# Performance work log

Hardware: AMD Instinct MI355X
Metric: run time of the kernel (lower is better)

The kernel has to match this reference:

```python
"""Two layers of a hybrid diffusion / flow-matching trunk with parallel head groups, run for a context pass and for a denoising step that share the same weights.

Each layer has three pre-RMSNorm sub-layers, all adaLN-modulated (shift, scale, gate from SiLU(cond) @ w_mod + b_mod):
  1) half-step SwiGLU FFN (residual weight 1/2),
  2) token mixing with parallel head groups: one combined input projection whose columns are split among
     A) differential attention (4 heads, two 64-d q/k maps per head, 128-d values, learned lambda, per-head RMSNorm),
     B) short gated convolution (256 channels, y = B * conv3(C * h), centred depthwise width-3),
     C) chunked spatial-gating MLP (4 groups x 64 channels, u * (W_s v + b), 128x128 position mixing per group, bidirectional),
     outputs concatenated into one output projection,
  3) half-step SwiGLU FFN (residual weight 1/2).
A final RMSNorm closes the trunk.

Context tokens (no position) are modulated by c_ctx and read only context tokens. Latent tokens (grid of width GRID_W,
2-D axial rotary on attention q/k) are modulated by c; their attention queries use ONE softmax per map over
[cached context keys ; latent keys]; convolution and chunk-MLP see the latent sequence alone.

Inputs:
  x_prompt (BATCH, SEQ, D_MODEL)              context tokens of group (i)
  x_sample (DEC_BATCH, DEC_SEQ, D_MODEL)      noisy latent tokens of group (ii)
  cache_k  (DEC_BATCH, DEPTH, ATTN_HEADS, PAST_LEN, 2*ATTN_DH)  cached context keys [k1|k2] per layer
  cache_v  (DEC_BATCH, DEPTH, ATTN_HEADS, PAST_LEN, 2*ATTN_DH)  cached context values per layer
  c        (DEC_BATCH, D_MODEL)               conditioning vectors of the denoising requests
  c_ctx    (D_MODEL,)                         learned conditioning vector for context tokens
  weights stacked over DEPTH.
Outputs (tuple): (y_prompt (BATCH, SEQ, D_MODEL), y_sample (DEC_BATCH, DEC_SEQ, D_MODEL),
  new_k (BATCH, DEPTH, ATTN_HEADS, SEQ, 2*ATTN_DH), new_v (BATCH, DEPTH, ATTN_HEADS, SEQ, 2*ATTN_DH))
"""
import math
import jax, jax.numpy as jnp
from jax import lax

D_MODEL = 1024
BATCH = 16
SEQ = 256
DEPTH = 2
DEC_BATCH = 8
DEC_SEQ = 1024
PAST_LEN = 256

GRID_W = 64
MIX_WIDTH = D_MODEL
ATTN_HEADS = 4
ATTN_DH = 64
ATTN_WIDTH = ATTN_HEADS * 2 * ATTN_DH
CONV_CH = MIX_WIDTH // 4
CHUNK = 128
CHUNK_GROUPS = 4
CHUNK_CH = MIX_WIDTH // 4
CHUNK_GDIM = CHUNK_CH // CHUNK_GROUPS
D_FF = 2816
N_MOD = 9
Q_BLOCK = 128
ROPE_BASE = 10000.0
ROPE_FREQS = ATTN_DH // 4
QKV_W = ATTN_HEADS * 2 * ATTN_DH
IN_SPLITS = (QKV_W, 2 * QKV_W, 3 * QKV_W,
             3 * QKV_W + CONV_CH, 3 * QKV_W + 2 * CONV_CH, 3 * QKV_W + 3 * CONV_CH,
             3 * QKV_W + 3 * CONV_CH + CHUNK_CH)
IN_WIDTH = 3 * QKV_W + 3 * CONV_CH + 2 * CHUNK_CH


def rms_norm(x, g, eps=1e-6):
    xf = x.astype(jnp.float32)
    y = xf * lax.rsqrt(jnp.mean(xf * xf, axis=-1, keepdims=True) + eps)
    return (y * g.astype(jnp.float32)).astype(x.dtype)


def swiglu(h, w_gu, w_d):
    g, u = jnp.split(h @ w_gu, 2, axis=-1)
    return (jax.nn.silu(g) * u) @ w_d


def axial_rope_tables(n_tokens):
    n_rows = n_tokens // GRID_W
    row = jnp.repeat(jnp.arange(n_rows, dtype=jnp.float32), GRID_W)
    col = jnp.tile(jnp.arange(GRID_W, dtype=jnp.float32), n_rows)
    inv = ROPE_BASE ** (-jnp.arange(ROPE_FREQS, dtype=jnp.float32) / ROPE_FREQS)
    ang = jnp.concatenate([row[:, None] * inv, col[:, None] * inv], axis=-1)
    return jnp.cos(ang), jnp.sin(ang)


def apply_rope(x, cos, sin):
    cos = cos[:, None, :].astype(x.dtype)
    sin = sin[:, None, :].astype(x.dtype)
    x1, x2 = jnp.split(x, 2, axis=-1)
    return jnp.concatenate([x1 * cos - x2 * sin, x2 * cos + x1 * sin], axis=-1)


def diff_attention(q, k, v, lam):
    B, H, Sq = q.shape[:3]
    nb = Sq // Q_BLOCK
    qb = q.reshape(B, H, nb, Q_BLOCK, 2, ATTN_DH).transpose(2, 0, 1, 3, 4, 5)
    scale = ATTN_DH ** -0.5

    def one_block(q_blk):
        s = jnp.einsum('bhqmd,bhkmd->bhmqk', q_blk, k).astype(jnp.float32) * scale
        p = jax.nn.softmax(s, axis=-1)
        a = p[:, :, 0] - lam * p[:, :, 1]
        return jnp.einsum('bhqk,bhkd->bhqd', a.astype(v.dtype), v)

    o = lax.map(one_block, qb)
    return o.transpose(1, 2, 0, 3, 4).reshape(B, H, Sq, 2 * ATTN_DH)


def token_mixers(h, p, layer_idx, rope, ctx_kv):
    B, S, _ = h.shape
    z = h @ p['w_in']
    q, k, v, gb, gc, hc, u, vc = jnp.split(z, IN_SPLITS, axis=-1)

    q = q.reshape(B, S, ATTN_HEADS, 2, ATTN_DH).transpose(0, 2, 1, 3, 4)
    k = k.reshape(B, S, ATTN_HEADS, 2, ATTN_DH).transpose(0, 2, 1, 3, 4)
    v = v.reshape(B, S, ATTN_HEADS, 2 * ATTN_DH).transpose(0, 2, 1, 3)
    if rope is None:
        keys, vals = k, v
        new_kv = (k.reshape(B, ATTN_HEADS, S, 2 * ATTN_DH), v)
    else:
        cos, sin = rope
        q = apply_rope(q, cos, sin)
        k = apply_rope(k, cos, sin)
        ck, cv = ctx_kv
        P = ck.shape[2]
        keys = jnp.concatenate([ck.reshape(B, ATTN_HEADS, P, 2, ATTN_DH).astype(k.dtype), k], axis=2)
        vals = jnp.concatenate([cv.astype(v.dtype), v], axis=2)
        new_kv = None
    lam_p = p['attn_lam'].astype(jnp.float32)
    lam_init = 0.8 - 0.6 * math.exp(-0.3 * layer_idx)
    lam = jnp.exp(jnp.sum(lam_p[0] * lam_p[1])) - jnp.exp(jnp.sum(lam_p[2] * lam_p[3])) + lam_init
    o = diff_attention(q, keys, vals, lam)
    o = rms_norm(o, p['attn_subln_g'][:, None, :]) * (1.0 - lam_init)
    y_attn = o.transpose(0, 2, 1, 3).reshape(B, S, ATTN_WIDTH)

    xc = gc * hc
    xp = jnp.pad(xc, ((0, 0), (1, 1), (0, 0)))
    w = p['conv_w']
    y_conv = gb * (w[0] * xp[:, :-2] + w[1] * xp[:, 1:-1] + w[2] * xp[:, 2:])

    nck = S // CHUNK
    vr = vc.reshape(B, nck, CHUNK, CHUNK_GROUPS, CHUNK_GDIM)
    sp = jnp.einsum('gpq,bnqgc->bnpgc', p['chunk_ws'], vr) + p['chunk_b'].T[None, None, :, :, None]
    y_chunk = u * sp.reshape(B, S, CHUNK_CH)

    y = jnp.concatenate([y_attn, y_conv, y_chunk], axis=-1) @ p['w_out']
    return y, new_kv


def trunk_layer(x, cond, p, layer_idx, rope, ctx_kv):
    m = jax.nn.silu(cond) @ p['w_mod'] + p['b_mod']
    sh1, sc1, g1, sh2, sc2, g2, sh3, sc3, g3 = jnp.split(m[:, None, :], N_MOD, axis=-1)
    h = rms_norm(x, p['norm_g'][0]) * (1.0 + sc1) + sh1
    x = x + 0.5 * g1 * swiglu(h, p['ffn1_w_gu'], p['ffn1_w_d'])
    h = rms_norm(x, p['norm_g'][1]) * (1.0 + sc2) + sh2
    y, new_kv = token_mixers(h, p, layer_idx, rope, ctx_kv)
    x = x + g2 * y
    h = rms_norm(x, p['norm_g'][2]) * (1.0 + sc3) + sh3
    x = x + 0.5 * g3 * swiglu(h, p['ffn2_w_gu'], p['ffn2_w_d'])
    return x, new_kv


def setup_inputs(seed: int = 0) -> dict:
    key = jax.random.key(seed)
    ks = jax.random.split(key, 24)
    f32 = jnp.float32

    def nrm(k, shape, scale):
        return jax.random.normal(k, shape, f32) * scale

    D, F = D_MODEL, D_FF
    return {
        "x_prompt": nrm(ks[0], (BATCH, SEQ, D), 1.0),
        "x_sample": nrm(ks[1], (DEC_BATCH, DEC_SEQ, D), 1.0),
        "cache_k": nrm(ks[2], (DEC_BATCH, DEPTH, ATTN_HEADS, PAST_LEN, 2 * ATTN_DH), 1.0),
        "cache_v": nrm(ks[3], (DEC_BATCH, DEPTH, ATTN_HEADS, PAST_LEN, 2 * ATTN_DH), 1.0),
        "c": nrm(ks[4], (DEC_BATCH, D), 1.0),
        "c_ctx": nrm(ks[5], (D,), 1.0),
        "w_mod": nrm(ks[6], (DEPTH, D, N_MOD * D), 0.5 * D ** -0.5),
        "b_mod": nrm(ks[7], (DEPTH, N_MOD * D), 0.02),
        "norm_g": 1.0 + nrm(ks[8], (DEPTH, 3, D), 0.02),
        "ffn1_w_gu": nrm(ks[9], (DEPTH, D, 2 * F), D ** -0.5),
        "ffn1_w_d": nrm(ks[10], (DEPTH, F, D), F ** -0.5),
        "ffn2_w_gu": nrm(ks[11], (DEPTH, D, 2 * F), D ** -0.5),
        "ffn2_w_d": nrm(ks[12], (DEPTH, F, D), F ** -0.5),
        "w_in": nrm(ks[13], (DEPTH, D, IN_WIDTH), D ** -0.5),
        "w_out": nrm(ks[14], (DEPTH, MIX_WIDTH, D), MIX_WIDTH ** -0.5),
        "attn_lam": nrm(ks[15], (DEPTH, 4, ATTN_DH), 0.1),
        "attn_subln_g": 1.0 + nrm(ks[16], (DEPTH, ATTN_HEADS, 2 * ATTN_DH), 0.02),
        "conv_w": nrm(ks[17], (DEPTH, 3, CONV_CH), 3 ** -0.5),
        "chunk_ws": nrm(ks[18], (DEPTH, CHUNK_GROUPS, CHUNK, CHUNK), CHUNK ** -0.5),
        "chunk_b": 1.0 + nrm(ks[19], (DEPTH, CHUNK_GROUPS, CHUNK), 0.1),
        "final_norm_g": 1.0 + nrm(ks[20], (D,), 0.02),
    }


def reference(x_prompt, x_sample, cache_k, cache_v, c, c_ctx, w_mod, b_mod, norm_g,
              ffn1_w_gu, ffn1_w_d, ffn2_w_gu, ffn2_w_d, w_in, w_out, attn_lam,
              attn_subln_g, conv_w, chunk_ws, chunk_b, final_norm_g):
    def layer_params(l):
        return dict(w_mod=w_mod[l], b_mod=b_mod[l], norm_g=norm_g[l],
                    ffn1_w_gu=ffn1_w_gu[l], ffn1_w_d=ffn1_w_d[l],
                    ffn2_w_gu=ffn2_w_gu[l], ffn2_w_d=ffn2_w_d[l],
                    w_in=w_in[l], w_out=w_out[l], attn_lam=attn_lam[l],
                    attn_subln_g=attn_subln_g[l], conv_w=conv_w[l],
                    chunk_ws=chunk_ws[l], chunk_b=chunk_b[l])

    xp = x_prompt
    ks_list, vs_list = [], []
    cond_ctx = c_ctx[None, :]
    for l in range(DEPTH):
        xp, (k_l, v_l) = trunk_layer(xp, cond_ctx, layer_params(l), l, None, None)
        ks_list.append(k_l)
        vs_list.append(v_l)
    y_prompt = rms_norm(xp, final_norm_g)
    new_k = jnp.stack(ks_list, axis=1)
    new_v = jnp.stack(vs_list, axis=1)

    xs = x_sample
    rope = axial_rope_tables(xs.shape[1])
    for l in range(DEPTH):
        xs, _ = trunk_layer(xs, c, layer_params(l), l, rope, (cache_k[:, l], cache_v[:, l]))
    y_sample = rms_norm(xs, final_norm_g)

    return (y_prompt, y_sample, new_k, new_v)
```

## Files before the change

### kernel.hip

```cpp
#include <hip/hip_runtime.h>
#include <hip/hip_cooperative_groups.h>
#include <cstdio>
#include <cstdint>
namespace cg = cooperative_groups;
namespace pg8 {
#define PG8_LAS __attribute__((address_space(3)))
typedef unsigned short bf16_t;
typedef short bf16x8 __attribute__((ext_vector_type(8)));
typedef float f32x4 __attribute__((ext_vector_type(4)));
typedef unsigned u32x4 __attribute__((ext_vector_type(4)));
constexpr int BM = 256, BK = 64, HALF = 128, HTB = HALF * BK * 2  , STAGE_BYTES = 8 * HTB, NXCD = 8, WGM = 8;

__host__ __device__ __forceinline__ int lds_byte(int r, int c) { const int st = (r >> 4) * 2 + (c >> 5), rr = r & 15, cc = c & 31, ob = rr * 64 + cc * 2; return st * 1024 + (ob ^ (((ob >> 9) & 1) << 5)); }
__host__ __device__ __forceinline__ void stage_rc(int b, int& R, int& C) { const int st = b / 1024, sb = b % 1024, swz = sb ^ (((sb >> 9) & 1) << 5); R = (st >> 1) * 16 + swz / 64; C = (st & 1) * 32 + (swz % 64) / 2; }
__host__ __device__ __forceinline__ int perm32(int rho) { const int n = rho >> 4, i = rho & 15; return 8 * (i >> 2) + 4 * n + (i & 3); }

struct Unit { int pm, pn; };
struct Gemm { const bf16_t* A; const bf16_t* Bt; int M, N, K; };

struct StaticOrder {
    int nM, nN, nwg, G, c;
    __host__ __device__ void init(int M, int N, int G_, int c_) { nM = M / BM; nN = N / BM; nwg = nM * nN; G = G_; c = c_; }
    __host__ __device__ void initmn(int nM_, int nN_, int G_, int c_) { nM = nM_; nN = nN_; nwg = nM * nN; G = G_; c = c_; }
    __host__ __device__ bool next(int i, Unit& u) const {
        const long L = (long)i * G + c; if (L >= nwg) return false;
        int wgid = (int)L; { const int q = nwg / NXCD, r = nwg % NXCD, xcd = wgid % NXCD, off = wgid / NXCD; wgid = (xcd < r ? xcd * (q + 1) : r * (q + 1) + (xcd - r) * q) + off; }
        const int nig = WGM * nN, gid = wgid / nig, fm = gid * WGM, gsz = (nM - fm) < WGM ? (nM - fm) : WGM;
        u.pm = fm + ((wgid % nig) % gsz); u.pn = (wgid % nig) / gsz; return true;
    }
    __device__ __forceinline__ void a_ready(const Unit&) const {}
    __device__ __forceinline__ void done(const Unit&) const {}
};

__device__ __forceinline__ unsigned cvt_pk_bf16(float lo, float hi) { unsigned r; asm volatile("v_cvt_pk_bf16_f32 %0, %1, %2" : "=v"(r) : "v"(lo), "v"(hi)); return r; }
typedef float f32x2 __attribute__((ext_vector_type(2)));
template <class Epi, class Sched, bool ALIGN_EPI = false, bool SP2 = false, int MB = 4>
__device__ __forceinline__ void gemm_phase(PG8_LAS unsigned char* lds, const Gemm g, const Sched& S, const Epi& E, int tid) {
    asm volatile("" : "+v"(tid));
    const int wid = __builtin_amdgcn_readfirstlane(tid >> 6), lane = tid & 63, wr = wid >> 2, wc = wid & 3, fr = lane & 15, fq = lane >> 4;
    const int K = g.K, nt = K / BK;
    unsigned voffA[2], voffB[2];
#pragma unroll
    for (int i = 0; i < 2; ++i) { int R, C; stage_rc(tid * 16 + i * 8192, R, C); const int Rb = Epi::PERM ? ((R & ~31) + perm32(R & 31)) : R;
        const int Ra = MB == 4 ? R : R - 16 * (R >> 6);
        voffA[i] = (unsigned)(Ra * K + C) * 2u; voffB[i] = (unsigned)(Rb * K + C) * 2u; }
    const size_t kstep = (size_t)(BK * 2);
    const size_t hstep = (size_t)HALF * K * 2;
    const size_t tstep = 2 * hstep;
    const size_t hstepA = (size_t)(32 * MB) * K * 2, tstepA = 2 * hstepA;
    const unsigned ldsw = (unsigned)wid * 1024u;
    const int aoff = lds_byte(wr * 64 + fr, fq * 8), boff = lds_byte(wc * 32 + fr, fq * 8);
#define PG8_SA(b, h) (((b) * 2 + (h)) * HTB)
#define PG8_SB(b, h) ((4 + (b) * 2 + (h)) * HTB)
#define PG8_STAGE(bufoff, gbase, voff) do { _Pragma("unroll") for (int _i = 0; _i < 2; ++_i) \
        __builtin_amdgcn_global_load_lds((const unsigned*)((const char*)(gbase) + (voff)[_i]), (PG8_LAS unsigned*)(lds + (bufoff) + ldsw + _i * 8192), 16, 0, 0); } while (0)
#define PG8_LDA(dst, b, h) do { _Pragma("unroll") for (int m = 0; m < MB; ++m) _Pragma("unroll") for (int k = 0; k < 2; ++k) dst[m][k] = *(const PG8_LAS bf16x8*)(lds + PG8_SA(b, h) + aoff + m * 2048 + k * 1024); } while (0)
#define PG8_LDB(dst, b, h) do { _Pragma("unroll") for (int n = 0; n < 2; ++n) _Pragma("unroll") for (int k = 0; k < 2; ++k) dst[n][k] = *(const PG8_LAS bf16x8*)(lds + PG8_SB(b, h) + boff + n * 2048 + k * 1024); } while (0)
#define PG8_MMA(ai, bj, At, Bt) do { __builtin_amdgcn_s_setprio(1); _Pragma("unroll") for (int m = 0; m < MB; ++m) _Pragma("unroll") for (int n = 0; n < 2; ++n) _Pragma("unroll") for (int k = 0; k < 2; ++k) \
        acc[ai][bj][m][n] = __builtin_amdgcn_mfma_f32_16x16x32_bf16(Bt[n][k], At[m][k], acc[ai][bj][m][n], 0, 0, 0); __builtin_amdgcn_s_setprio(0); } while (0)
#define PG8_WAIT_V(n) asm volatile("s_waitcnt vmcnt(" #n ")" ::: "memory")
#define PG8_WAIT_L(n) asm volatile("s_waitcnt lgkmcnt(" #n ")" ::: "memory")
#define PG8_BAR __builtin_amdgcn_s_barrier()
#define PG8_SCHED __builtin_amdgcn_sched_barrier(0)
    Unit cur, nxt; int ui = 0;
    if (!S.next(0, cur)) return;
    PG8_LAS float* tabs = (PG8_LAS float*)(lds + STAGE_BYTES + 1024);
    if constexpr (Epi::HAS_TAB) { typename Epi::Pre p0_ = E.pre_load(cur, tid); E.pre_store(p0_, tabs, tid); }
    f32x4 acc[2][2][4][2];
#pragma unroll
    for (int a = 0; a < 2; ++a)
#pragma unroll
        for (int b = 0; b < 2; ++b)
#pragma unroll
            for (int m = 0; m < 4; ++m)
#pragma unroll
                for (int n = 0; n < 2; ++n) acc[a][b][m][n] = (f32x4){0.f, 0.f, 0.f, 0.f};
    bf16x8 At[4][2], B0[2][2], B1[2][2];
    const char* cA = (const char*)g.A + (size_t)cur.pm * tstepA; const char* cB = (const char*)g.Bt + (size_t)cur.pn * tstep;
    S.a_ready(cur);
    if constexpr (SP2) {
        PG8_STAGE(PG8_SB(0, 0), cB, voffB); PG8_STAGE(PG8_SB(0, 1), cB + hstep, voffB); PG8_STAGE(PG8_SA(0, 0), cA, voffA); PG8_STAGE(PG8_SA(0, 1), cA + hstepA, voffA);
        if (wr == 1) PG8_BAR;
        PG8_WAIT_V(2); PG8_BAR;
        PG8_STAGE(PG8_SB(1, 0), cB + kstep, voffB); PG8_STAGE(PG8_SA(1, 0), cA + kstep, voffA); PG8_STAGE(PG8_SB(1, 1), cB + hstep + kstep, voffB);
        PG8_WAIT_V(6); PG8_BAR;
    } else {
        PG8_STAGE(PG8_SB(0, 0), cB, voffB); PG8_STAGE(PG8_SA(0, 0), cA, voffA); PG8_STAGE(PG8_SB(0, 1), cB + hstep, voffB); PG8_STAGE(PG8_SA(0, 1), cA + hstepA, voffA);
        if (wr == 1) PG8_BAR;
        PG8_WAIT_V(4); PG8_BAR;
        PG8_STAGE(PG8_SB(1, 0), cB + kstep, voffB); PG8_STAGE(PG8_SA(1, 0), cA + kstep, voffA); PG8_STAGE(PG8_SB(1, 1), cB + hstep + kstep, voffB);
        PG8_WAIT_V(6); PG8_BAR;
    }
    for (;;) {
        const bool has_next = S.next(ui + 1, nxt);
        const char* nA = has_next ? (const char*)g.A + (size_t)nxt.pm * tstepA : cA; const char* nB = has_next ? (const char*)g.Bt + (size_t)nxt.pn * tstep : cB;
        for (int t = 0; t < nt; t += 2) {
            const bool last = (t == nt - 2);
            const char* a1 = cA + (size_t)(t + 1) * kstep;
            const char* a2 = last ? nA : cA + (size_t)(t + 2) * kstep; const char* b2 = last ? nB : cB + (size_t)(t + 2) * kstep;
            const char* a3 = a2 + kstep; const char* b3 = b2 + kstep;
            if (last && has_next) S.a_ready(nxt);
            if constexpr (SP2) {
            PG8_LDB(B0, 0, 0); PG8_LDB(B1, 0, 1); PG8_SCHED; PG8_LDA(At, 0, 0); PG8_STAGE(PG8_SA(1, 1), a1 + hstepA, voffA);
            PG8_WAIT_V(8); PG8_WAIT_L(0); PG8_BAR; PG8_MMA(0, 0, At, B0); PG8_MMA(0, 1, At, B1); PG8_BAR; PG8_SCHED;
            PG8_LDA(At, 0, 1); PG8_STAGE(PG8_SB(0, 0), b2, voffB); PG8_STAGE(PG8_SB(0, 1), b2 + hstep, voffB); PG8_STAGE(PG8_SA(0, 0), a2, voffA);
            PG8_WAIT_V(8); PG8_WAIT_L(0); PG8_BAR; PG8_MMA(1, 0, At, B0); PG8_MMA(1, 1, At, B1); PG8_BAR; PG8_SCHED;
            PG8_LDB(B0, 1, 0); PG8_LDB(B1, 1, 1); PG8_SCHED; PG8_LDA(At, 1, 0); PG8_STAGE(PG8_SA(0, 1), a2 + hstepA, voffA);
            PG8_WAIT_V(8); PG8_WAIT_L(0); PG8_BAR; PG8_MMA(0, 0, At, B0); PG8_MMA(0, 1, At, B1); PG8_BAR; PG8_SCHED;
            PG8_LDA(At, 1, 1); PG8_STAGE(PG8_SB(1, 0), b3, voffB); PG8_STAGE(PG8_SB(1, 1), b3 + hstep, voffB); PG8_STAGE(PG8_SA(1, 0), a3, voffA);
            PG8_WAIT_V(8); PG8_WAIT_L(0); PG8_BAR; PG8_MMA(1, 0, At, B0); PG8_MMA(1, 1, At, B1); PG8_BAR; PG8_SCHED;
            } else {
            PG8_LDB(B0, 0, 0); PG8_SCHED; PG8_LDA(At, 0, 0); PG8_STAGE(PG8_SA(1, 1), a1 + hstepA, voffA);
            PG8_WAIT_L(8); PG8_BAR; PG8_WAIT_L(0); PG8_MMA(0, 0, At, B0); PG8_BAR; PG8_SCHED;
            PG8_LDB(B1, 0, 1); PG8_STAGE(PG8_SB(0, 0), b2, voffB);
            PG8_BAR; PG8_WAIT_L(0); PG8_MMA(0, 1, At, B1); PG8_BAR;
            PG8_LDA(At, 0, 1); PG8_STAGE(PG8_SA(0, 0), a2, voffA);
            PG8_BAR; PG8_WAIT_L(0); PG8_MMA(1, 0, At, B0); PG8_BAR; PG8_SCHED;
            PG8_STAGE(PG8_SB(0, 1), b2 + hstep, voffB);
            PG8_WAIT_V(6); PG8_BAR; PG8_MMA(1, 1, At, B1); PG8_BAR;
            PG8_LDB(B0, 1, 0); PG8_SCHED; PG8_LDA(At, 1, 0); PG8_STAGE(PG8_SA(0, 1), a2 + hstepA, voffA);
            PG8_WAIT_L(8); PG8_BAR; PG8_WAIT_L(0); PG8_MMA(0, 0, At, B0); PG8_BAR; PG8_SCHED;
            PG8_LDB(B1, 1, 1); PG8_STAGE(PG8_SB(1, 0), b3, voffB);
            PG8_BAR; PG8_WAIT_L(0); PG8_MMA(0, 1, At, B1); PG8_BAR;
            PG8_LDA(At, 1, 1); PG8_STAGE(PG8_SA(1, 0), a3, voffA);
            PG8_BAR; PG8_WAIT_L(0); PG8_MMA(1, 0, At, B0); PG8_BAR; PG8_SCHED;
            PG8_STAGE(PG8_SB(1, 1), b3 + hstep, voffB);
            PG8_WAIT_V(6); PG8_BAR; PG8_MMA(1, 1, At, B1); PG8_BAR;
            }
        }
        if constexpr (ALIGN_EPI) { if (wr == 0) PG8_BAR; }
        if constexpr (Epi::HAS_TAB) {
            typename Epi::Pre pn_; if (has_next) pn_ = E.pre_load(nxt, tid);
            E(acc, cur, wr, wc, fr, fq, tabs + (ui & 1) * Epi::TABSZ);
            if (has_next) E.pre_store(pn_, tabs + ((ui + 1) & 1) * Epi::TABSZ, tid);
            S.done(cur);
        } else
        if constexpr (!Epi::AFTER_DRAIN) { E(acc, cur, wr, wc, fr, fq); S.done(cur); }
        if (!has_next) break;
#pragma unroll
        for (int a = 0; a < 2; ++a)
#pragma unroll
            for (int b = 0; b < 2; ++b)
#pragma unroll
                for (int m = 0; m < 4; ++m)
#pragma unroll
                    for (int n = 0; n < 2; ++n) acc[a][b][m][n] = (f32x4){0.f, 0.f, 0.f, 0.f};
        cur = nxt; cA = nA; cB = nB; ++ui;
        if constexpr (ALIGN_EPI) { if (wr == 1) PG8_BAR; }
    }
    PG8_WAIT_V(0);
    if constexpr (!ALIGN_EPI) { if (wr == 0) PG8_BAR; }
    PG8_BAR;
    if constexpr (Epi::AFTER_DRAIN) { E.fused(acc, cur, wr, wc, fr, fq, lds, wid, lane); S.done(cur); }
#undef PG8_SA
#undef PG8_SB
#undef PG8_STAGE
#undef PG8_LDA
#undef PG8_LDB
#undef PG8_MMA
#undef PG8_WAIT_V
#undef PG8_WAIT_L
#undef PG8_BAR
#undef PG8_SCHED
}
}

constexpr int D = 1024, FF = 2816, NGU = 5632, NIN = 2816;
constexpr int M_CTX = 4096, M = 12288;
constexpr int NMOD = 9216;
constexpr size_t MiB = 1u << 20;
constexpr size_t WS_MOD = 1 * MiB, WS_ROPE = 1 * MiB + 768 * 1024, WS_W = 2 * MiB;
constexpr size_t W_GU1 = 0, W_D1 = 11534336, W_IN = 17301504, W_OUT = 23068672, W_GU2 = 25165824, W_D2 = 36700160, W_LAYER = 42467328;
constexpr size_t WS_X = WS_W + 2 * W_LAYER;
constexpr size_t WS_H = WS_X + (size_t)M * D * 4;
constexpr size_t WS_Y = WS_H + (size_t)M * D * 2;
constexpr size_t WS_ACT = WS_Y + (size_t)M * D * 2;
constexpr size_t WS_END = WS_ACT + (size_t)M * FF * 2;
constexpr size_t WS_BIAS = WS_END;
constexpr int NBIAS = NGU + NIN + NGU, BOFF_GU1 = 0, BOFF_IN = NGU, BOFF_GU2 = NGU + NIN;
constexpr size_t WS_PSS = WS_BIAS + (size_t)2 * 9 * NBIAS * 4;
constexpr size_t WS_END2 = WS_PSS + (size_t)M * 16 * 4;
constexpr int LDS_BYTES = 147456;
constexpr int NTHREADS = 512;

#define LAS __attribute__((address_space(3)))
typedef unsigned short bf16;
typedef unsigned v4u __attribute__((ext_vector_type(4)));
typedef unsigned v2u __attribute__((ext_vector_type(2)));
typedef float f32x4 __attribute__((ext_vector_type(4)));
typedef short bf16x8 __attribute__((ext_vector_type(8)));
typedef short s16x4 __attribute__((ext_vector_type(4)));

struct Args { const float* in[21]; float* out; unsigned char* ws; };
typedef const __attribute__((address_space(4))) Args* KArgs;
__device__ __forceinline__ int lane_id_fresh() { int l; asm volatile("v_mbcnt_lo_u32_b32 %0, -1, 0\n\tv_mbcnt_hi_u32_b32 %0, -1, %0" : "=v"(l)); return l; }
__device__ __forceinline__ KArgs kargs() { KArgs p = (KArgs)__builtin_amdgcn_kernarg_segment_ptr(); asm volatile("" : "+s"(p)); return p; }

__device__ __forceinline__ unsigned pk2(float lo, float hi) { return pg8::cvt_pk_bf16(lo, hi); }
__device__ __forceinline__ v4u pack8(f32x4 a, f32x4 b) { v4u w; w.x = pk2(a[0], a[1]); w.y = pk2(a[2], a[3]); w.z = pk2(b[0], b[1]); w.w = pk2(b[2], b[3]); return w; }
__device__ __forceinline__ float bflo(unsigned u) { return __uint_as_float(u << 16); }
__device__ __forceinline__ float bfhi(unsigned u) { return __uint_as_float(u & 0xffff0000u); }
__device__ __forceinline__ float wave_sum(float v) {
#pragma unroll
    for (int o = 1; o < 64; o <<= 1) v += __shfl_xor(v, o);
    return v;
}
__device__ __forceinline__ float xmax16_32(float v) {
    auto a = __builtin_amdgcn_permlane16_swap(__float_as_uint(v), __float_as_uint(v), false, false); v = fmaxf(__uint_as_float(a[0]), __uint_as_float(a[1]));
    auto b = __builtin_amdgcn_permlane32_swap(__float_as_uint(v), __float_as_uint(v), false, false); return fmaxf(__uint_as_float(b[0]), __uint_as_float(b[1]));
}
__device__ __forceinline__ float xsum16_32(float v) {
    auto a = __builtin_amdgcn_permlane16_swap(__float_as_uint(v), __float_as_uint(v), false, false); v = __uint_as_float(a[0]) + __uint_as_float(a[1]);
    auto b = __builtin_amdgcn_permlane32_swap(__float_as_uint(v), __float_as_uint(v), false, false); return __uint_as_float(b[0]) + __uint_as_float(b[1]);
}
__device__ __forceinline__ float silu_f(float x) { return x * __builtin_amdgcn_rcpf(1.f + __builtin_amdgcn_exp2f(-1.4426950408889634f * x)); }

__device__ __forceinline__ void load_rstd(const float* PSS, int row0, int fq, float (&rstd)[2][4]) {
#pragma unroll
    for (int ai = 0; ai < 2; ++ai)
#pragma unroll
        for (int m = 0; m < 4; ++m) {
            const f32x4 t = *((const f32x4*)(PSS + (unsigned)(row0 + ai * 128 + m * 16) * 16) + fq);
            rstd[ai][m] = (t[0] + t[1]) + (t[2] + t[3]);
        }
#pragma unroll
    for (int ai = 0; ai < 2; ++ai)
#pragma unroll
        for (int m = 0; m < 4; ++m) {
            float q = rstd[ai][m]; q += __shfl_xor(q, 16); q += __shfl_xor(q, 32);
            rstd[ai][m] = 1.f / sqrtf(q * (1.f / D) + 1e-6f);
        }
}
struct TabPre { f32x4 a, b, c, d; };
__device__ __forceinline__ TabPre tab_pre_load(const unsigned char* ws, int bias_off, const pg8::Unit& u, int tid) {
    TabPre p;
    if (tid < 256) { const f32x4* pp = (const f32x4*)((const float*)(ws + WS_PSS) + (unsigned)(u.pm * 256 + tid) * 16); p.a = pp[0]; p.b = pp[1]; p.c = pp[2]; p.d = pp[3]; }
    else { const int cond = u.pm < 16 ? 0 : 1 + ((u.pm - 16) >> 2);
        p.a[0] = ((const float*)(ws + WS_BIAS))[(unsigned)(bias_off + cond * NBIAS + u.pn * 256 + (tid - 256))]; p.b = p.a; p.c = p.a; p.d = p.a; }
    return p;
}
__device__ __forceinline__ void tab_pre_store(const TabPre& p, LAS float* tab, int tid) {
    if (tid < 256) { const f32x4 t = (p.a + p.b) + (p.c + p.d); tab[tid] = 1.f / sqrtf(((t[0] + t[1]) + (t[2] + t[3])) * (1.f / D) + 1e-6f); }
    else tab[tid] = p.a[0];
}
struct EpiSwiglu {
    static constexpr bool PERM = true, AFTER_DRAIN = false, HAS_TAB = true; static constexpr int TABSZ = 512;
    typedef TabPre Pre;
    unsigned char* ws; int bias_off;
    __device__ __forceinline__ Pre pre_load(const pg8::Unit& u, int tid) const { return tab_pre_load(ws, bias_off, u, tid); }
    __device__ __forceinline__ void pre_store(const Pre& p, LAS float* tab, int tid) const { tab_pre_store(p, tab, tid); }
    __device__ __forceinline__ void operator()(const f32x4 (&acc)[2][2][4][2], const pg8::Unit& u, int wr, int wc, int fr, int fq, const LAS float* tab) const {
        bf16* ACT = (bf16*)(ws + WS_ACT);
        const int row0 = u.pm * 256 + wr * 64 + fr, j0 = u.pn * 128 + wc * 32 + 8 * fq;
        const LAS float* bp = tab + 256 + wc * 32 + 8 * fq;
        const f32x4 bg0 = *(const LAS f32x4*)bp, bg1 = *(const LAS f32x4*)(bp + 4), bu0 = *(const LAS f32x4*)(bp + 128), bu1 = *(const LAS f32x4*)(bp + 132);
#pragma unroll
        for (int ai = 0; ai < 2; ++ai)
#pragma unroll
            for (int m = 0; m < 4; ++m) {
                bf16* p = ACT + (unsigned)((row0 + ai * 128 + m * 16) * FF + j0);
                const float r = tab[wr * 64 + ai * 128 + m * 16 + fr];
                const f32x4 g0 = acc[ai][0][m][0] * r + bg0, g1 = acc[ai][0][m][1] * r + bg1, u0 = acc[ai][1][m][0] * r + bu0, u1 = acc[ai][1][m][1] * r + bu1;
                f32x4 o0, o1;
#pragma unroll
                for (int e = 0; e < 4; ++e) { o0[e] = g0[e] * u0[e] * __builtin_amdgcn_rcpf(1.f + __builtin_amdgcn_exp2f(-g0[e])); o1[e] = g1[e] * u1[e] * __builtin_amdgcn_rcpf(1.f + __builtin_amdgcn_exp2f(-g1[e])); }
                *(v4u*)p = pack8(o0, o1);
            }
    }
};
struct EpiRes {
    static constexpr bool PERM = true, AFTER_DRAIN = false, HAS_TAB = false;
    const float* in_ctx; const float* in_lat; unsigned char* ws; const float* gnext; int gate_off, sc_off; float gs;
    __device__ __forceinline__ void operator()(const f32x4 (&acc)[2][2][4][2], const pg8::Unit& u, int wr, int wc, int fr, int fq) const {
        const int cond = u.pm < 16 ? 0 : 1 + ((u.pm - 16) >> 2);
        float* out = (float*)(ws + WS_X); bf16* XA = (bf16*)(ws + WS_H); float* PSS = (float*)(ws + WS_PSS);
        const float* gp = (const float*)(ws + WS_MOD) + gate_off + (unsigned)cond * NMOD;
        const float* scp = (const float*)(ws + WS_MOD) + sc_off + (unsigned)cond * NMOD;
        const float* base = u.pm < 16 ? in_ctx : in_lat;
        const int row0 = u.pm * 256 + wr * 64 + fr, col0 = u.pn * 256 + wc * 32 + 8 * fq;
        float ss[2][4];
#pragma unroll
        for (int bj = 0; bj < 2; ++bj) {
            const int cb = col0 + bj * 128;
            const f32x4 gv0 = *(const f32x4*)(gp + cb) * gs, gv1 = *(const f32x4*)(gp + cb + 4) * gs;
            f32x4 an0 = (f32x4){0.f, 0.f, 0.f, 0.f}, an1 = an0;
            if (gnext) { an0 = *(const f32x4*)(gnext + cb) * (*(const f32x4*)(scp + cb) + 1.f); an1 = *(const f32x4*)(gnext + cb + 4) * (*(const f32x4*)(scp + cb + 4) + 1.f); }
#pragma unroll
            for (int ai = 0; ai < 2; ++ai)
#pragma unroll
                for (int m = 0; m < 4; ++m) {
                    const unsigned off = (unsigned)(row0 + ai * 128 + m * 16) * D + cb;
                    const f32x4 b0 = *(const f32x4*)(base + off), b1 = *(const f32x4*)(base + off + 4);
                    const f32x4 o0 = b0 + gv0 * acc[ai][bj][m][0], o1 = b1 + gv1 * acc[ai][bj][m][1];
                    *(f32x4*)(out + off) = o0; *(f32x4*)(out + off + 4) = o1;
                    if (gnext) {
                        const float q = ((o0[0] * o0[0] + o0[1] * o0[1]) + (o0[2] * o0[2] + o0[3] * o0[3])) + ((o1[0] * o1[0] + o1[1] * o1[1]) + (o1[2] * o1[2] + o1[3] * o1[3]));
                        ss[ai][m] = bj == 0 ? q : ss[ai][m] + q;
                        *(v4u*)(XA + off) = pack8(o0 * an0, o1 * an1);
                    }
                    if (m & 1) asm volatile("" ::: "memory");
                }
        }
        if (gnext) {
#pragma unroll
            for (int ai = 0; ai < 2; ++ai)
#pragma unroll
                for (int m = 0; m < 4; ++m) {
                    const float q = xsum16_32(ss[ai][m]);
                    if (fq == 0) PSS[(unsigned)(row0 + ai * 128 + m * 16) * 16 + u.pn * 4 + wc] = q;
                }
        }
    }
};
struct EpiRes3 {
    static constexpr bool PERM = true, AFTER_DRAIN = false, HAS_TAB = false;
    const float* in_ctx; const float* in_lat; unsigned char* ws; const float* gnext; int gate_off, sc_off; float gs;
    __device__ __forceinline__ void operator()(const f32x4 (&acc)[2][2][4][2], const pg8::Unit& u, int wr, int wc, int fr, int fq) const {
        float* out = (float*)(ws + WS_X); bf16* XA = (bf16*)(ws + WS_H); float* PSS = (float*)(ws + WS_PSS);
        const float* gp0 = (const float*)(ws + WS_MOD) + gate_off;
        const float* scp0 = (const float*)(ws + WS_MOD) + sc_off;
        const int rb0 = u.pm * 192 + wr * 48, col0 = u.pn * 256 + wc * 32 + 8 * fq;
        float ss[2][3];
#pragma unroll
        for (int bj = 0; bj < 2; ++bj) {
            const int cb = col0 + bj * 128;
            f32x4 gn0 = (f32x4){0.f, 0.f, 0.f, 0.f}, gn1 = gn0;
            if (gnext) { gn0 = *(const f32x4*)(gnext + cb); gn1 = *(const f32x4*)(gnext + cb + 4); }
#pragma unroll
            for (int ai = 0; ai < 2; ++ai)
#pragma unroll
                for (int m = 0; m < 3; ++m) {
                    const int rb = rb0 + ai * 96 + m * 16;
                    const int cond = rb < M_CTX ? 0 : 1 + ((rb - M_CTX) >> 10);
                    const float* base = rb < M_CTX ? in_ctx : in_lat;
                    const float* gp = gp0 + (unsigned)(cond * NMOD + cb);
                    const f32x4 gv0 = *(const f32x4*)gp * gs, gv1 = *(const f32x4*)(gp + 4) * gs;
                    const unsigned off = (unsigned)((rb + fr) * D + cb);
                    const f32x4 b0 = *(const f32x4*)(base + off), b1 = *(const f32x4*)(base + off + 4);
                    const f32x4 o0 = b0 + gv0 * acc[ai][bj][m][0], o1 = b1 + gv1 * acc[ai][bj][m][1];
                    *(f32x4*)(out + off) = o0; *(f32x4*)(out + off + 4) = o1;
                    if (gnext) {
                        const float* sp = scp0 + (unsigned)(cond * NMOD + cb);
                        const f32x4 an0 = gn0 * (*(const f32x4*)sp + 1.f), an1 = gn1 * (*(const f32x4*)(sp + 4) + 1.f);
                        const float q = ((o0[0] * o0[0] + o0[1] * o0[1]) + (o0[2] * o0[2] + o0[3] * o0[3])) + ((o1[0] * o1[0] + o1[1] * o1[1]) + (o1[2] * o1[2] + o1[3] * o1[3]));
                        ss[ai][m] = bj == 0 ? q : ss[ai][m] + q;
                        *(v4u*)(XA + off) = pack8(o0 * an0, o1 * an1);
                    }
                }
// ... 104 lines not shown
                    const float r = rp[ai * 96 + m * 16]; WIN3_BV();
                    f32x4 a0 = acc[ai][0][m][0] * r + bv00, a1 = acc[ai][0][m][1] * r + bv01, b0 = acc[ai][1][m][0] * r + bv10, b1 = acc[ai][1][m][1] * r + bv11;
                    if (lat) {
                        const int t = (row - M_CTX) & 1023; const int pos = fq < 2 ? (t >> 6) : (t & 63);
                        const float* cp = rc + pos * 16 + 8 * (fq & 1); const float* sp = rs + pos * 16 + 8 * (fq & 1);
                        const f32x4 c0 = *(const f32x4*)cp, c1 = *(const f32x4*)(cp + 4), s0 = *(const f32x4*)sp, s1 = *(const f32x4*)(sp + 4);
                        const f32x4 na0 = a0 * c0 - b0 * s0, na1 = a1 * c1 - b1 * s1, nb0 = b0 * c0 + a0 * s0, nb1 = b1 * c1 + a1 * s1;
                        a0 = na0; a1 = na1; b0 = nb0; b1 = nb1;
                    }
                    bf16* zp = Z + (unsigned)(row * NIN + lc);
                    *(v4u*)zp = pack8(a0, a1); *(v4u*)(zp + 32) = pack8(b0, b1);
                    if (!lat && pn >= 2) {
                        const int kc = lc - 512, hh = kc >> 7, dd = kc & 127;
                        float* kp = newk + (unsigned)(((((row >> 8) * 2 + layer) * 4 + hh) * 256 + (row & 255)) * 128 + dd);
                        *(f32x4*)kp = a0; *(f32x4*)(kp + 4) = a1; *(f32x4*)(kp + 32) = b0; *(f32x4*)(kp + 36) = b1;
                    }
                    asm volatile("" ::: "memory");
                }
        } else {
            const int col = 256 * pn + 32 * wc + 8 * fq;
#pragma unroll
            for (int ai = 0; ai < 2; ++ai)
#pragma unroll
                for (int m = 0; m < 3; ++m) {
                    const int rb = rb0 + ai * 96 + m * 16, row = rb + fr; const bool lat = rb >= M_CTX;
                    const float r = rp[ai * 96 + m * 16]; WIN3_BV();
                    const f32x4 a0 = acc[ai][0][m][0] * r + bv00, a1 = acc[ai][0][m][1] * r + bv01, b0 = acc[ai][1][m][0] * r + bv10, b1 = acc[ai][1][m][1] * r + bv11;
                    bf16* zp = Z + (unsigned)(row * NIN + col);
                    *(v4u*)zp = pack8(a0, a1); *(v4u*)(zp + 128) = pack8(b0, b1);
                    if (!lat && pn < 6) {
                        const int vc = col - 1024, hh = vc >> 7, dd = vc & 127;
                        float* vp = newv + (unsigned)(((((row >> 8) * 2 + layer) * 4 + hh) * 256 + (row & 255)) * 128 + dd);
                        *(f32x4*)vp = a0; *(f32x4*)(vp + 4) = a1; *(f32x4*)(vp + 256 * 128) = b0; *(f32x4*)(vp + 256 * 128 + 4) = b1;
                    }
                    asm volatile("" ::: "memory");
                }
        }
#undef WIN3_BV
    }
};

__device__ __forceinline__ void p0_mod(LAS unsigned char* lds, KArgs A, int tid) {
    LAS float* sc = (LAS float*)lds;
    LAS float* red = (LAS float*)(lds + 36864);
    for (int idx = tid; idx < 9 * 1024; idx += NTHREADS) { const int c = idx >> 10, k = idx & 1023; const float x = c == 0 ? A->in[5][k] : A->in[4][(c - 1) * 1024 + k]; sc[idx] = x / (1.f + __expf(-x)); }
    __syncthreads();
    float* MOD = (float*)(A->ws + WS_MOD);
    for (int it = blockIdx.x; it < 256; it += gridDim.x) {
        const int l = it >> 7, col0 = (it & 127) * 72;
        if (tid < 504) {
            const int kg = tid / 18, c4 = tid % 18;
            f32x4 acc[9];
#pragma unroll
            for (int c = 0; c < 9; ++c) acc[c] = (f32x4){0.f, 0.f, 0.f, 0.f};
            const float* wp = A->in[6] + (size_t)l * 1024 * NMOD + col0 + 4 * c4;
#pragma unroll 4
            for (int k = kg; k < 1024; k += 28) {
                const f32x4 w = *(const f32x4*)(wp + (size_t)k * NMOD);
#pragma unroll
                for (int c = 0; c < 9; ++c) acc[c] += w * sc[c * 1024 + k];
            }
#pragma unroll
            for (int c = 0; c < 9; ++c)
#pragma unroll
                for (int e = 0; e < 4; ++e) red[(kg * 9 + c) * 72 + 4 * c4 + e] = acc[c][e];
        }
        __syncthreads();
        for (int idx = tid; idx < 648; idx += NTHREADS) {
            const int c = idx / 72, j = idx % 72; float s = A->in[7][l * NMOD + col0 + j];
            for (int kg = 0; kg < 28; ++kg) s += red[(kg * 9 + c) * 72 + j];
            MOD[(size_t)(l * 9 + c) * NMOD + col0 + j] = s;
        }
        __syncthreads();
    }
}
__device__ __forceinline__ void transpose_item(const float* W, int K, int N, bf16* WT, LAS float* scr, int item, int lane, int kind) {
    const int nblk = N / 32, kb = item / nblk, nb = item % nblk, k0 = 64 * kb, n0 = 32 * nb;
    int ln0 = n0;
    if (kind == 1) { const int pn = n0 >> 8, w = n0 & 255; ln0 = (w >> 7) * FF + 128 * pn + (w & 127); }
    else if (kind == 2 && n0 < 1024) { const int pn = n0 >> 8, w = n0 & 255; ln0 = 256 * pn + 64 * ((w & 127) >> 5) + 32 * (w >> 7); }
#pragma unroll 8
    for (int i = 0; i < 32; ++i) { const int kk = 2 * i + (lane >> 5); scr[kk * 33 + (lane & 31)] = W[(size_t)(k0 + kk) * N + ln0 + (lane & 31)]; }
    asm volatile("s_waitcnt lgkmcnt(0)" ::: "memory");
    const float wsc = kind == 1 ? (((n0 & 255) < 128) ? 1.4426950408889634f : 0.6931471805599453f) : 1.f;
    const int c = lane & 7;
#pragma unroll
    for (int j = 0; j < 4; ++j) { const int n = (lane >> 3) + 8 * j; const LAS float* s = scr + (8 * c) * 33 + n;
        v4u o; o.x = pk2(s[0 * 33] * wsc, s[1 * 33] * wsc); o.y = pk2(s[2 * 33] * wsc, s[3 * 33] * wsc); o.z = pk2(s[4 * 33] * wsc, s[5 * 33] * wsc); o.w = pk2(s[6 * 33] * wsc, s[7 * 33] * wsc);
        *(v4u*)(WT + (size_t)(n0 + n) * K + k0 + 8 * c) = o; }
    asm volatile("s_waitcnt lgkmcnt(0)" ::: "memory");
}
__device__ __forceinline__ void p0_weights(LAS unsigned char* lds, KArgs A, int gw, int NGW, int wave, int lane) {
    LAS float* scr = (LAS float*)(lds + wave * 16384);
    constexpr int I_GU = 16 * 176, I_D = 44 * 32, I_IN = 16 * 88, I_OUT = 16 * 32, I_LAYER = 2 * I_GU + 2 * I_D + I_IN + I_OUT;
    for (int it = gw; it < 2 * I_LAYER; it += NGW) {
        const int l = it / I_LAYER; int r = it % I_LAYER;
        unsigned char* wl = A->ws + WS_W + (size_t)l * W_LAYER;
        if (r < I_GU) { transpose_item(A->in[9] + (size_t)l * D * NGU, D, NGU, (bf16*)(wl + W_GU1), scr, r, lane, 1); continue; } r -= I_GU;
        if (r < I_D) { transpose_item(A->in[10] + (size_t)l * FF * D, FF, D, (bf16*)(wl + W_D1), scr, r, lane, 0); continue; } r -= I_D;
        if (r < I_IN) { transpose_item(A->in[13] + (size_t)l * D * NIN, D, NIN, (bf16*)(wl + W_IN), scr, r, lane, 2); continue; } r -= I_IN;
        if (r < I_OUT) { transpose_item(A->in[14] + (size_t)l * D * D, D, D, (bf16*)(wl + W_OUT), scr, r, lane, 0); continue; } r -= I_OUT;
        if (r < I_GU) { transpose_item(A->in[11] + (size_t)l * D * NGU, D, NGU, (bf16*)(wl + W_GU2), scr, r, lane, 1); continue; } r -= I_GU;
        transpose_item(A->in[12] + (size_t)l * FF * D, FF, D, (bf16*)(wl + W_D2), scr, r, lane, 0);
    }
}

__device__ __forceinline__ void xa_phase(const float* in_ctx, const float* in_lat, const float* g, const float* modl, int isc, bf16* XA, float* PSS, int gw, int NGW, int lane) {
    asm volatile("" : "+v"(lane));
    for (int m = gw; m < M; m += NGW) {
        const float* xrow = (m < M_CTX ? in_ctx : in_lat) + (size_t)m * D;
        const int cond = m < M_CTX ? 0 : 1 + ((m - M_CTX) >> 10);
        const f32x4* sc4 = (const f32x4*)(modl + (size_t)cond * NMOD + isc * 1024);
        const f32x4* g4 = (const f32x4*)g; const f32x4* x4 = (const f32x4*)xrow;
        f32x4 v[4]; float ss = 0.f;
#pragma unroll
        for (int j = 0; j < 4; ++j) { v[j] = x4[lane + 64 * j]; ss += (v[j].x * v[j].x + v[j].y * v[j].y) + (v[j].z * v[j].z + v[j].w * v[j].w); }
        ss = wave_sum(ss);
        if (lane < 16) PSS[(size_t)m * 16 + lane] = lane == 0 ? ss : 0.f;
        v2u* o = (v2u*)(XA + (size_t)m * D);
#pragma unroll
        for (int j = 0; j < 4; ++j) {
            const int k4 = lane + 64 * j;
            const f32x4 r = v[j] * g4[k4] * (sc4[k4] + 1.f);
            v2u w; w.x = pk2(r.x, r.y); w.y = pk2(r.z, r.w); o[k4] = w;
        }
    }
}
__device__ __forceinline__ void bias_phase(LAS unsigned char* lds, KArgs A, int bxv, int G, int tid, int wave, int lane) {
    const int combo = bxv % 6, l = combo / 3, sidx = combo % 3;
    const int N = sidx == 1 ? NIN : NGU;
    const int boff = sidx == 0 ? BOFF_GU1 : (sidx == 1 ? BOFF_IN : BOFF_GU2);
    const bf16* Wt = (const bf16*)(A->ws + WS_W + (size_t)l * W_LAYER + (sidx == 0 ? W_GU1 : (sidx == 1 ? W_IN : W_GU2)));
    const float* MOD = (const float*)(A->ws + WS_MOD) + (size_t)l * 9 * NMOD + sidx * 3 * 1024;
    float* BIAS = (float*)(A->ws + WS_BIAS) + (size_t)l * 9 * NBIAS + boff;
    LAS bf16* shh = (LAS bf16*)lds;
    LAS bf16* shl = (LAS bf16*)(lds + 32768);
    __syncthreads();
    for (int idx = tid; idx < 16 * 1024; idx += NTHREADS) {
        const int c = idx >> 10, k = idx & 1023;
        const float v = c < 9 ? MOD[(size_t)c * NMOD + k] : 0.f;
        const unsigned hi = pk2(v, 0.f) & 0xffffu; const float r = v - __uint_as_float(hi << 16);
        shh[idx] = (bf16)hi; shl[idx] = (bf16)(pk2(r, 0.f) & 0xffffu);
    }
    __syncthreads();
    const int i16 = lane & 15, kg = lane >> 4;
    const int nwg = (G - combo + 5) / 6;
    const int wslot = (bxv / 6) * 8 + wave, nslots = nwg * 8;
    for (int task = wslot; task < N / 16; task += nslots) {
        const bf16* wp = Wt + (size_t)(task * 16 + i16) * D + 8 * kg;
        f32x4 acc = (f32x4){0.f, 0.f, 0.f, 0.f};
#pragma unroll 8
        for (int ks = 0; ks < 32; ++ks) {
            const bf16x8 a = *(const bf16x8*)(wp + 32 * ks);
            const bf16x8 bh = *(const LAS bf16x8*)(shh + i16 * 1024 + 32 * ks + 8 * kg), bl = *(const LAS bf16x8*)(shl + i16 * 1024 + 32 * ks + 8 * kg);
            acc = __builtin_amdgcn_mfma_f32_16x16x32_bf16(a, bh, acc, 0, 0, 0);
            acc = __builtin_amdgcn_mfma_f32_16x16x32_bf16(a, bl, acc, 0, 0, 0);
        }
        if (i16 < 9) *(f32x4*)(BIAS + (size_t)i16 * NBIAS + task * 16 + 4 * kg) = acc;
    }
    __syncthreads();
}
__device__ __forceinline__ void final_norm(const float* X, const float* g, float* out, int gw, int NGW, int lane) {
    for (int m = gw; m < M; m += NGW) {
        const f32x4* x4 = (const f32x4*)(X + (size_t)m * D); const f32x4* g4 = (const f32x4*)g;
        f32x4 v[4]; float ss = 0.f;
#pragma unroll
        for (int j = 0; j < 4; ++j) { v[j] = x4[lane + 64 * j]; ss += (v[j].x * v[j].x + v[j].y * v[j].y) + (v[j].z * v[j].z + v[j].w * v[j].w); }
        const float rstd = 1.f / sqrtf(wave_sum(ss) * (1.f / D) + 1e-6f);
        f32x4* o = (f32x4*)(out + (size_t)m * D);
#pragma unroll
        for (int j = 0; j < 4; ++j) o[lane + 64 * j] = v[j] * rstd * g4[lane + 64 * j];
// ... 399 lines not shown
```

Measured before the change: 1.424 ms.

## Skip redundant A-tile staging in idle waves for MB=3 GEMM, undo weight prescale

```diff
diff --git a/kernel.hip b/kernel.hip
--- a/kernel.hip
+++ b/kernel.hip
@@ -39,6 +39,7 @@
     asm volatile("" : "+v"(tid));
     const int wid = __builtin_amdgcn_readfirstlane(tid >> 6), lane = tid & 63, wr = wid >> 2, wc = wid & 3, fr = lane & 15, fq = lane >> 4;
     const int K = g.K, nt = K / BK;
+    const bool lightw = SP2 && MB == 3 && wid >= 6;
     unsigned voffA[2], voffB[2];
 #pragma unroll
     for (int i = 0; i < 2; ++i) { int R, C; stage_rc(tid * 16 + i * 8192, R, C); const int Rb = Epi::PERM ? ((R & ~31) + perm32(R & 31)) : R;
@@ -59,6 +60,8 @@
 #define PG8_MMA(ai, bj, At, Bt) do { __builtin_amdgcn_s_setprio(1); _Pragma("unroll") for (int m = 0; m < MB; ++m) _Pragma("unroll") for (int n = 0; n < 2; ++n) _Pragma("unroll") for (int k = 0; k < 2; ++k) \
         acc[ai][bj][m][n] = __builtin_amdgcn_mfma_f32_16x16x32_bf16(Bt[n][k], At[m][k], acc[ai][bj][m][n], 0, 0, 0); __builtin_amdgcn_s_setprio(0); } while (0)
 #define PG8_WAIT_V(n) asm volatile("s_waitcnt vmcnt(" #n ")" ::: "memory")
+#define PG8_STAGE_A(bufoff, gbase, voff) do { if (!lightw) PG8_STAGE(bufoff, gbase, voff); } while (0)
+#define PG8_WAIT_VL(n, nl) do { if (lightw) asm volatile("s_waitcnt vmcnt(" #nl ")" ::: "memory"); else asm volatile("s_waitcnt vmcnt(" #n ")" ::: "memory"); } while (0)
 #define PG8_WAIT_L(n) asm volatile("s_waitcnt lgkmcnt(" #n ")" ::: "memory")
 #define PG8_BAR __builtin_amdgcn_s_barrier()
 #define PG8_SCHED __builtin_amdgcn_sched_barrier(0)
@@ -79,11 +82,11 @@
     const char* cA = (const char*)g.A + (size_t)cur.pm * tstepA; const char* cB = (const char*)g.Bt + (size_t)cur.pn * tstep;
     S.a_ready(cur);
     if constexpr (SP2) {
-        PG8_STAGE(PG8_SB(0, 0), cB, voffB); PG8_STAGE(PG8_SB(0, 1), cB + hstep, voffB); PG8_STAGE(PG8_SA(0, 0), cA, voffA); PG8_STAGE(PG8_SA(0, 1), cA + hstepA, voffA);
+        PG8_STAGE(PG8_SB(0, 0), cB, voffB); PG8_STAGE(PG8_SB(0, 1), cB + hstep, voffB); PG8_STAGE_A(PG8_SA(0, 0), cA, voffA); PG8_STAGE_A(PG8_SA(0, 1), cA + hstepA, voffA);
         if (wr == 1) PG8_BAR;
-        PG8_WAIT_V(2); PG8_BAR;
-        PG8_STAGE(PG8_SB(1, 0), cB + kstep, voffB); PG8_STAGE(PG8_SA(1, 0), cA + kstep, voffA); PG8_STAGE(PG8_SB(1, 1), cB + hstep + kstep, voffB);
-        PG8_WAIT_V(6); PG8_BAR;
+        PG8_WAIT_VL(2, 0); PG8_BAR;
+        PG8_STAGE(PG8_SB(1, 0), cB + kstep, voffB); PG8_STAGE_A(PG8_SA(1, 0), cA + kstep, voffA); PG8_STAGE(PG8_SB(1, 1), cB + hstep + kstep, voffB);
+        PG8_WAIT_VL(6, 4); PG8_BAR;
     } else {
         PG8_STAGE(PG8_SB(0, 0), cB, voffB); PG8_STAGE(PG8_SA(0, 0), cA, voffA); PG8_STAGE(PG8_SB(0, 1), cB + hstep, voffB); PG8_STAGE(PG8_SA(0, 1), cA + hstepA, voffA);
         if (wr == 1) PG8_BAR;
@@ -101,14 +104,14 @@
             const char* a3 = a2 + kstep; const char* b3 = b2 + kstep;
             if (last && has_next) S.a_ready(nxt);
             if constexpr (SP2) {
-            PG8_LDB(B0, 0, 0); PG8_LDB(B1, 0, 1); PG8_SCHED; PG8_LDA(At, 0, 0); PG8_STAGE(PG8_SA(1, 1), a1 + hstepA, voffA);
-            PG8_WAIT_V(8); PG8_WAIT_L(0); PG8_BAR; PG8_MMA(0, 0, At, B0); PG8_MMA(0, 1, At, B1); PG8_BAR; PG8_SCHED;
-            PG8_LDA(At, 0, 1); PG8_STAGE(PG8_SB(0, 0), b2, voffB); PG8_STAGE(PG8_SB(0, 1), b2 + hstep, voffB); PG8_STAGE(PG8_SA(0, 0), a2, voffA);
-            PG8_WAIT_V(8); PG8_WAIT_L(0); PG8_BAR; PG8_MMA(1, 0, At, B0); PG8_MMA(1, 1, At, B1); PG8_BAR; PG8_SCHED;
-            PG8_LDB(B0, 1, 0); PG8_LDB(B1, 1, 1); PG8_SCHED; PG8_LDA(At, 1, 0); PG8_STAGE(PG8_SA(0, 1), a2 + hstepA, voffA);
-            PG8_WAIT_V(8); PG8_WAIT_L(0); PG8_BAR; PG8_MMA(0, 0, At, B0); PG8_MMA(0, 1, At, B1); PG8_BAR; PG8_SCHED;
-            PG8_LDA(At, 1, 1); PG8_STAGE(PG8_SB(1, 0), b3, voffB); PG8_STAGE(PG8_SB(1, 1), b3 + hstep, voffB); PG8_STAGE(PG8_SA(1, 0), a3, voffA);
-            PG8_WAIT_V(8); PG8_WAIT_L(0); PG8_BAR; PG8_MMA(1, 0, At, B0); PG8_MMA(1, 1, At, B1); PG8_BAR; PG8_SCHED;
+            PG8_LDB(B0, 0, 0); PG8_LDB(B1, 0, 1); PG8_SCHED; PG8_LDA(At, 0, 0); PG8_STAGE_A(PG8_SA(1, 1), a1 + hstepA, voffA);
+            PG8_WAIT_VL(8, 4); PG8_WAIT_L(0); PG8_BAR; PG8_MMA(0, 0, At, B0); PG8_MMA(0, 1, At, B1); PG8_BAR; PG8_SCHED;
+            PG8_LDA(At, 0, 1); PG8_STAGE(PG8_SB(0, 0), b2, voffB); PG8_STAGE(PG8_SB(0, 1), b2 + hstep, voffB); PG8_STAGE_A(PG8_SA(0, 0), a2, voffA);
+            PG8_WAIT_VL(8, 4); PG8_WAIT_L(0); PG8_BAR; PG8_MMA(1, 0, At, B0); PG8_MMA(1, 1, At, B1); PG8_BAR; PG8_SCHED;
+            PG8_LDB(B0, 1, 0); PG8_LDB(B1, 1, 1); PG8_SCHED; PG8_LDA(At, 1, 0); PG8_STAGE_A(PG8_SA(0, 1), a2 + hstepA, voffA);
+            PG8_WAIT_VL(8, 4); PG8_WAIT_L(0); PG8_BAR; PG8_MMA(0, 0, At, B0); PG8_MMA(0, 1, At, B1); PG8_BAR; PG8_SCHED;
+            PG8_LDA(At, 1, 1); PG8_STAGE(PG8_SB(1, 0), b3, voffB); PG8_STAGE(PG8_SB(1, 1), b3 + hstep, voffB); PG8_STAGE_A(PG8_SA(1, 0), a3, voffA);
+            PG8_WAIT_VL(8, 4); PG8_WAIT_L(0); PG8_BAR; PG8_MMA(1, 0, At, B0); PG8_MMA(1, 1, At, B1); PG8_BAR; PG8_SCHED;
             } else {
             PG8_LDB(B0, 0, 0); PG8_SCHED; PG8_LDA(At, 0, 0); PG8_STAGE(PG8_SA(1, 1), a1 + hstepA, voffA);
             PG8_WAIT_L(8); PG8_BAR; PG8_WAIT_L(0); PG8_MMA(0, 0, At, B0); PG8_BAR; PG8_SCHED;
@@ -159,6 +162,8 @@
 #undef PG8_LDB
 #undef PG8_MMA
 #undef PG8_WAIT_V
+#undef PG8_WAIT_VL
+#undef PG8_STAGE_A
 #undef PG8_WAIT_L
 #undef PG8_BAR
 #undef PG8_SCHED
@@ -263,7 +268,7 @@
                 const f32x4 g0 = acc[ai][0][m][0] * r + bg0, g1 = acc[ai][0][m][1] * r + bg1, u0 = acc[ai][1][m][0] * r + bu0, u1 = acc[ai][1][m][1] * r + bu1;
                 f32x4 o0, o1;
 #pragma unroll
-                for (int e = 0; e < 4; ++e) { o0[e] = g0[e] * u0[e] * __builtin_amdgcn_rcpf(1.f + __builtin_amdgcn_exp2f(-g0[e])); o1[e] = g1[e] * u1[e] * __builtin_amdgcn_rcpf(1.f + __builtin_amdgcn_exp2f(-g1[e])); }
+                for (int e = 0; e < 4; ++e) { o0[e] = silu_f(g0[e]) * u0[e]; o1[e] = silu_f(g1[e]) * u1[e]; }
                 *(v4u*)p = pack8(o0, o1);
             }
     }
@@ -534,11 +539,10 @@
 #pragma unroll 8
     for (int i = 0; i < 32; ++i) { const int kk = 2 * i + (lane >> 5); scr[kk * 33 + (lane & 31)] = W[(size_t)(k0 + kk) * N + ln0 + (lane & 31)]; }
     asm volatile("s_waitcnt lgkmcnt(0)" ::: "memory");
-    const float wsc = kind == 1 ? (((n0 & 255) < 128) ? 1.4426950408889634f : 0.6931471805599453f) : 1.f;
     const int c = lane & 7;
 #pragma unroll
     for (int j = 0; j < 4; ++j) { const int n = (lane >> 3) + 8 * j; const LAS float* s = scr + (8 * c) * 33 + n;
-        v4u o; o.x = pk2(s[0 * 33] * wsc, s[1 * 33] * wsc); o.y = pk2(s[2 * 33] * wsc, s[3 * 33] * wsc); o.z = pk2(s[4 * 33] * wsc, s[5 * 33] * wsc); o.w = pk2(s[6 * 33] * wsc, s[7 * 33] * wsc);
+        v4u o; o.x = pk2(s[0 * 33], s[1 * 33]); o.y = pk2(s[2 * 33], s[3 * 33]); o.z = pk2(s[4 * 33], s[5 * 33]); o.w = pk2(s[6 * 33], s[7 * 33]);
         *(v4u*)(WT + (size_t)(n0 + n) * K + k0 + 8 * c) = o; }
     asm volatile("s_waitcnt lgkmcnt(0)" ::: "memory");
 }
```

After: 1.403 ms. No clear change (-1.5%).
